# Kernel tuning notes

Measured on AMD Instinct MI355X. Metric: run time of the kernel, lower is better.

Reference implementation:

```python
"""Hybrid parallel-branch decoder trunk: DEPTH layers, each with four gated token-mixing branches and a conv-gated MLP.

Per layer (pre-norm residual):
  h = RMSNorm(x)
  one combined input projection h @ W_in, columns partitioned among:
    A  forgetting attention (FoX): softmax(q.k/sqrt(d) + F_t - F_s), F = cumsum(log sigmoid(forget logits)), QK-norm
    B  Griffin recurrent branch: causal conv(4) -> RG-LRU (associative scan) * gelu(gate branch)
    C  stick-breaking attention: A[t,s] = sigmoid(z_ts) * prod_{s<j<t} (1 - sigmoid(z_tj)), strictly causal
    M  cross-attention into 256 memory tokens (4 heads, QK-norm)
    G  four per-channel merge gates
  each branch -> its own (W_i -> D_MODEL) projection; mixed = sum_i sigmoid(G_i) * branch_i
  x += mixed @ W_out
  x += W_down( silu(causal_conv3(RMSNorm(x) @ W_gate)) * (RMSNorm(x) @ W_val) )

Inputs:  x (BATCH, SEQ, D_MODEL) float32, mem (BATCH, 256, D_MODEL) float32, per-layer parameters stacked on a leading DEPTH axis.
Output:  (BATCH, SEQ, D_MODEL).
"""
import jax, jax.numpy as jnp
from jax import lax

D_MODEL = 1024
BATCH = 2
SEQ = 8192
DEPTH = 4

N_MEM = 256
HEAD_DIM = 64
FOX_HEADS = D_MODEL // HEAD_DIM
FOX_W = FOX_HEADS * HEAD_DIM
SB_HEADS = D_MODEL // HEAD_DIM
SB_W = SB_HEADS * HEAD_DIM
LRU_W = D_MODEL
LRU_BLOCKS = D_MODEL // HEAD_DIM
LRU_BW = LRU_W // LRU_BLOCKS
LRU_CONV = 4
LRU_C = 8.0
MEM_HEADS = 4
MEM_HD = D_MODEL // MEM_HEADS
MEM_W = MEM_HEADS * MEM_HD
N_BRANCH = 4
BRANCH_W = D_MODEL
D_FF = ((8 * D_MODEL // 3 + 255) // 256) * 256
FFN_CONV = 3
Q_BLOCK = 128
EPS = 1e-6
N_IN = 3 * FOX_W + FOX_HEADS + 2 * LRU_W + 3 * SB_W + MEM_W + N_BRANCH * D_MODEL


def _column_slices():
    widths = (("fox_q", FOX_W), ("fox_k", FOX_W), ("fox_v", FOX_W), ("fox_f", FOX_HEADS),
              ("lru_x", LRU_W), ("lru_g", LRU_W),
              ("sb_q", SB_W), ("sb_k", SB_W), ("sb_v", SB_W),
              ("mem_q", MEM_W), ("gates", N_BRANCH * D_MODEL))
    out, start = {}, 0
    for name, w in widths:
        out[name] = (start, start + w)
        start += w
    return out


def _rms(x, g):
    x32 = x.astype(jnp.float32)
    y = x32 * lax.rsqrt(jnp.mean(x32 * x32, axis=-1, keepdims=True) + EPS)
    return (y * g.astype(jnp.float32)).astype(x.dtype)


def _causal_dwconv(x, w, b):
    k, s = w.shape[0], x.shape[1]
    xp = jnp.pad(x, ((0, 0), (k - 1, 0), (0, 0)))
    out = b
    for i in range(k):
        out = out + xp[:, i:i + s] * w[i]
    return out


def _heads(t, n):
    b, s, _ = t.shape
    return t.reshape(b, s, n, -1).transpose(0, 2, 1, 3)


def _merge_heads(t):
    b, h, s, d = t.shape
    return t.transpose(0, 2, 1, 3).reshape(b, s, h * d)


def _fox_attention(q, k, v, log_f):
    b, h, s, d = q.shape
    nb = s // Q_BLOCK
    scale = d ** -0.5
    cum_f = jnp.cumsum(log_f, axis=-1)
    q_blk = q.reshape(b, h, nb, Q_BLOCK, d).transpose(2, 0, 1, 3, 4)
    f_blk = cum_f.reshape(b, h, nb, Q_BLOCK).transpose(2, 0, 1, 3)
    k_pos = jnp.arange(s)

    def block(args):
        qi, fi, bi = args
        q_pos = bi * Q_BLOCK + jnp.arange(Q_BLOCK)
        logits = jnp.einsum('bhqd,bhkd->bhqk', qi, k) * scale + (fi[..., :, None] - cum_f[..., None, :])
        logits = jnp.where(k_pos[None, :] <= q_pos[:, None], logits, -jnp.inf)
        p = jax.nn.softmax(logits, axis=-1)
        return jnp.einsum('bhqk,bhkd->bhqd', p, v)

    out = lax.map(block, (q_blk, f_blk, jnp.arange(nb)))
    return out.transpose(1, 2, 0, 3, 4).reshape(b, h, s, d)


def _stick_breaking_attention(q, k, v):
    b, h, s, d = q.shape
    nb = s // Q_BLOCK
    scale = d ** -0.5
    q_blk = q.reshape(b, h, nb, Q_BLOCK, d).transpose(2, 0, 1, 3, 4)
    k_pos = jnp.arange(s)

    def block(args):
        qi, bi = args
        q_pos = bi * Q_BLOCK + jnp.arange(Q_BLOCK)
        causal = k_pos[None, :] < q_pos[:, None]
        z = jnp.einsum('bhqd,bhkd->bhqk', qi, k) * scale
        log_1m_beta = jnp.where(causal, jax.nn.log_sigmoid(-z), 0.0)
        excl = lax.cumsum(log_1m_beta, axis=3, reverse=True) - log_1m_beta
        weights = jnp.where(causal, jnp.exp(jax.nn.log_sigmoid(z) + excl), 0.0)
        return jnp.einsum('bhqk,bhkd->bhqd', weights, v)

    out = lax.map(block, (q_blk, jnp.arange(nb)))
    return out.transpose(1, 2, 0, 3, 4).reshape(b, h, s, d)


def _mem_attention(q, k, v):
    scale = q.shape[-1] ** -0.5
    p = jax.nn.softmax(jnp.einsum('bhsd,bhmd->bhsm', q, k) * scale, axis=-1)
    return jnp.einsum('bhsm,bhmd->bhsd', p, v)


def _rg_lru_branch(x, gate, conv_w, conv_b, w_a, b_a, w_x, b_x, lam):
    b, s, w = x.shape
    xc = _causal_dwconv(x, conv_w, conv_b).astype(jnp.float32)
    xg = xc.reshape(b, s, LRU_BLOCKS, LRU_BW)
    r = jax.nn.sigmoid(jnp.einsum('bsnd,nde->bsne', xg, w_a).reshape(b, s, w) + b_a)
    i = jax.nn.sigmoid(jnp.einsum('bsnd,nde->bsne', xg, w_x).reshape(b, s, w) + b_x)
    log_a = -LRU_C * r * jax.nn.softplus(-lam)
    a = jnp.exp(log_a)
    u = jnp.sqrt(-jnp.expm1(2.0 * log_a)) * (i * xc)

    def combine(c1, c2):
        a1, h1 = c1
        a2, h2 = c2
        return a1 * a2, a2 * h1 + h2

    _, hs = lax.associative_scan(combine, (a, u), axis=1)
    return hs * jax.nn.gelu(gate.astype(jnp.float32))


def setup_inputs(seed: int = 0) -> dict:
    key = jax.random.key(seed)
    ks = jax.random.split(key, 32)
    f32 = jnp.float32

    def nrm(k, shape, scale):
        return jax.random.normal(k, shape, f32) * scale

    def gain(k, shape):
        return 1.0 + 0.02 * jax.random.normal(k, shape, f32)

    res_scale = (2 * DEPTH) ** -0.5
    u = jax.random.uniform(ks[12], (DEPTH, LRU_W), f32, 0.9, 0.999)
    sig = u ** (1.0 / LRU_C)
    lru_lambda = jnp.log(sig) - jnp.log1p(-sig)
    return {
        "x": nrm(ks[0], (BATCH, SEQ, D_MODEL), 1.0),
        "mem": nrm(ks[1], (BATCH, N_MEM, D_MODEL), 1.0),
        "attn_norm_g": gain(ks[2], (DEPTH, D_MODEL)),
        "mem_norm_g": gain(ks[3], (DEPTH, D_MODEL)),
        "w_in": nrm(ks[4], (DEPTH, D_MODEL, N_IN), D_MODEL ** -0.5),
        "b_forget": jax.random.uniform(ks[5], (DEPTH, FOX_HEADS), f32, 2.0, 6.0),
        "fox_q_norm_g": gain(ks[6], (DEPTH, HEAD_DIM)),
        "fox_k_norm_g": gain(ks[7], (DEPTH, HEAD_DIM)),
        "lru_conv_w": nrm(ks[8], (DEPTH, LRU_CONV, LRU_W), LRU_CONV ** -0.5),
        "lru_conv_b": nrm(ks[9], (DEPTH, LRU_W), 0.01),
        "lru_w_a": nrm(ks[10], (DEPTH, LRU_BLOCKS, LRU_BW, LRU_BW), LRU_BW ** -0.5),
        "lru_b_a": nrm(ks[11], (DEPTH, LRU_W), 0.01),
        "lru_w_x": nrm(ks[13], (DEPTH, LRU_BLOCKS, LRU_BW, LRU_BW), LRU_BW ** -0.5),
        "lru_b_x": nrm(ks[14], (DEPTH, LRU_W), 0.01),
        "lru_lambda": lru_lambda,
        "w_mem_kv": nrm(ks[15], (DEPTH, D_MODEL, 2 * MEM_W), D_MODEL ** -0.5),
        "mem_q_norm_g": gain(ks[16], (DEPTH, MEM_HD)),
        "mem_k_norm_g": gain(ks[17], (DEPTH, MEM_HD)),
        "b_gate": nrm(ks[18], (DEPTH, N_BRANCH, D_MODEL), 0.01),
        "w_branch": nrm(ks[19], (DEPTH, N_BRANCH, BRANCH_W, D_MODEL), BRANCH_W ** -0.5),
        "w_out": nrm(ks[20], (DEPTH, D_MODEL, D_MODEL), D_MODEL ** -0.5 * res_scale),
        "ffn_norm_g": gain(ks[21], (DEPTH, D_MODEL)),
        "w_up": nrm(ks[22], (DEPTH, D_MODEL, 2 * D_FF), D_MODEL ** -0.5),
        "ffn_conv_w": nrm(ks[23], (DEPTH, FFN_CONV, D_FF), FFN_CONV ** -0.5),
        "ffn_conv_b": nrm(ks[24], (DEPTH, D_FF), 0.01),
        "w_down": nrm(ks[25], (DEPTH, D_FF, D_MODEL), D_FF ** -0.5 * res_scale),
    }


def reference(x, mem, attn_norm_g, mem_norm_g, w_in, b_forget, fox_q_norm_g, fox_k_norm_g,
              lru_conv_w, lru_conv_b, lru_w_a, lru_b_a, lru_w_x, lru_b_x, lru_lambda,
              w_mem_kv, mem_q_norm_g, mem_k_norm_g, b_gate, w_branch, w_out,
              ffn_norm_g, w_up, ffn_conv_w, ffn_conv_b, w_down):
    f32 = jnp.float32
    cols = _column_slices()
    b, s, _ = x.shape
    for l in range(DEPTH):
        h = _rms(x, attn_norm_g[l])
        w_l = w_in[l]

        def proj(name):
            lo, hi = cols[name]
            return h @ w_l[:, lo:hi]

        fq = _rms(_heads(proj("fox_q"), FOX_HEADS), fox_q_norm_g[l]).astype(f32)
        fk = _rms(_heads(proj("fox_k"), FOX_HEADS), fox_k_norm_g[l]).astype(f32)
        fv = _heads(proj("fox_v"), FOX_HEADS).astype(f32)
        log_f = jax.nn.log_sigmoid(proj("fox_f").astype(f32) + b_forget[l]).transpose(0, 2, 1)
        y_fox = _merge_heads(_fox_attention(fq, fk, fv, log_f))

        y_lru = _rg_lru_branch(proj("lru_x"), proj("lru_g"), lru_conv_w[l], lru_conv_b[l],
                               lru_w_a[l], lru_b_a[l], lru_w_x[l], lru_b_x[l], lru_lambda[l])

        sq = _heads(proj("sb_q"), SB_HEADS).astype(f32)
        sk = _heads(proj("sb_k"), SB_HEADS).astype(f32)
        sv = _heads(proj("sb_v"), SB_HEADS).astype(f32)
        y_sb = _merge_heads(_stick_breaking_attention(sq, sk, sv))

        mem_n = _rms(mem, mem_norm_g[l])
        w_kv = w_mem_kv[l]
        mk = _rms(_heads(mem_n @ w_kv[:, :MEM_W], MEM_HEADS), mem_k_norm_g[l]).astype(f32)
        mv = _heads(mem_n @ w_kv[:, MEM_W:], MEM_HEADS).astype(f32)
        mq = _rms(_heads(proj("mem_q"), MEM_HEADS), mem_q_norm_g[l]).astype(f32)
        y_mem = _merge_heads(_mem_attention(mq, mk, mv))

        branches = jnp.stack([y_fox, y_lru, y_sb, y_mem], axis=2).astype(x.dtype)
        gates = jax.nn.sigmoid(proj("gates").reshape(b, s, N_BRANCH, D_MODEL) + b_gate[l])
        projected = jnp.einsum('bsnc,ncd->bsnd', branches, w_branch[l])
        mixed = jnp.sum(gates * projected, axis=2)
        x = x + mixed @ w_out[l]

        h2 = _rms(x, ffn_norm_g[l])
        w_u = w_up[l]
        gate_pre = _causal_dwconv(h2 @ w_u[:, :D_FF], ffn_conv_w[l], ffn_conv_b[l])
        val = h2 @ w_u[:, D_FF:]
        x = x + (jax.nn.silu(gate_pre) * val) @ w_down[l]
    return x
```

## Files before the change

kernel.hip:

```cpp
#include <hip/hip_runtime.h>
#include <cstdio>
#include <cstdint>
#include <hip/hip_cooperative_groups.h>

typedef unsigned short bf16_t;
constexpr int BATCH = 2, SEQ = 8192, DM = 1024, DEPTH = 4, T = BATCH * SEQ;
constexpr int NMEM = 256, NIN = 13328, DFF = 2816;
constexpr float EPS = 1e-6f;
constexpr float LOG2E = 1.4426950408889634f;
constexpr float C2 = 0.125f * LOG2E;
constexpr float SB_THR = -104.0f;

__device__ __forceinline__ float bf2f(bf16_t b) { return __uint_as_float(((unsigned)b) << 16); }
__device__ __forceinline__ bf16_t f2bf(float f) { unsigned u = __float_as_uint(f); return (bf16_t)((u + 0x7fffu + ((u >> 16) & 1u)) >> 16); }
__device__ __forceinline__ float bfr(float f) { return bf2f(f2bf(f)); }
__device__ __forceinline__ float wave_sum(float v) {
#pragma unroll
    for (int o = 1; o < 64; o <<= 1) v += __shfl_xor(v, o);
    return v;
}
__device__ __forceinline__ float softplusf(float x) { return fmaxf(x, 0.f) + log1pf(__expf(-fabsf(x))); }
__device__ __forceinline__ float logsigmoidf(float x) { return -softplusf(-x); }
__device__ __forceinline__ float sigmoidf_(float x) { return 1.f / (1.f + __expf(-x)); }
__device__ __forceinline__ float gelu_tanh(float x) { const float u = 0.7978845608028654f * (x + 0.044715f * x * x * x); return 0.5f * x * (1.f + tanhf(u)); }
// ... 943 lines not shown
        uint2 o; o.x = pk2(v[j][0], v[j][1]); o.y = pk2(v[j][2], v[j][3]); ((uint2*)hrow)[lane + 64 * j] = o; }
    if (do_logf) {
        float p[16];
#pragma unroll
        for (int h = 0; h < 16; ++h) { float a = 0.f;
#pragma unroll
            for (int j = 0; j < 4; ++j) { const f32x4 w = *(const LAS f32x4*)(WfT + h * 1024 + (lane + 64 * j) * 4); a += (v[j][0] * w[0] + v[j][1] * w[1]) + (v[j][2] * w[2] + v[j][3] * w[3]); }
            p[h] = a; if ((h & 3) == 3) __builtin_amdgcn_sched_barrier(0); }
        const bool b5 = lane & 32, b4 = lane & 16, b3 = lane & 8, b2 = lane & 4;
        float q8[8], q4[4], q2[2];
#pragma unroll
        for (int i = 0; i < 8; ++i) { const float send = b5 ? p[i] : p[i + 8], keep = b5 ? p[i + 8] : p[i]; q8[i] = keep + __shfl_xor(send, 32); }
#pragma unroll
        for (int i = 0; i < 4; ++i) { const float send = b4 ? q8[i] : q8[i + 4], keep = b4 ? q8[i + 4] : q8[i]; q4[i] = keep + __shfl_xor(send, 16); }
#pragma unroll
        for (int i = 0; i < 2; ++i) { const float send = b3 ? q4[i] : q4[i + 2], keep = b3 ? q4[i + 2] : q4[i]; q2[i] = keep + __shfl_xor(send, 8); }
        float q1 = (b2 ? q2[1] : q2[0]) + __shfl_xor(b2 ? q2[0] : q2[1], 4);
        q1 += __shfl_xor(q1, 2); q1 += __shfl_xor(q1, 1);
        const int h = (b5 ? 8 : 0) + (b4 ? 4 : 0) + (b3 ? 2 : 0) + (b2 ? 1 : 0);
        if ((lane & 3) == 0) { const int b = row / SEQ, t = row % SEQ; LOGF[((size_t)b * 16 + h) * SEQ + t] = logsigmoidf(q1 + bfg[h]); }
    }
}
__device__ __forceinline__ void norm_rows(const float* __restrict__ x, int nrows, int gw, int NGW, const float* __restrict__ g, bf16_t* __restrict__ H, const LAS float* WfT, bool do_logf, const float* __restrict__ bfg, float* __restrict__ LOGF, int lane) {
    f32x4 nx[4];
    if (gw < nrows) {
#pragma unroll
        for (int j = 0; j < 4; ++j) nx[j] = ((const f32x4*)(x + (size_t)gw * DM))[lane + 64 * j]; }
    for (int m = gw; m < nrows; m += NGW) {
        f32x4 v[4];
#pragma unroll
        for (int j = 0; j < 4; ++j) v[j] = nx[j];
        if (m + NGW < nrows) {
#pragma unroll
            for (int j = 0; j < 4; ++j) nx[j] = ((const f32x4*)(x + (size_t)(m + NGW) * DM))[lane + 64 * j]; }
        norm_row(v, g, H + (size_t)m * DM, WfT, do_logf, bfg, LOGF, m, lane);
    }
}
__device__ __forceinline__ void headnorm64_row(bf16_t* row, const float* __restrict__ g, float scale, int lane) {
    u32x4* p = (u32x4*)row + lane * 2; u32x4 a = p[0], b = p[1];
    float v[16] = {blo(a.x), bhi(a.x), blo(a.y), bhi(a.y), blo(a.z), bhi(a.z), blo(a.w), bhi(a.w), blo(b.x), bhi(b.x), blo(b.y), bhi(b.y), blo(b.z), bhi(b.z), blo(b.w), bhi(b.w)};
    float ss = 0.f;
#pragma unroll
    for (int i = 0; i < 16; ++i) ss += v[i] * v[i];
    ss += __shfl_xor(ss, 1); ss += __shfl_xor(ss, 2);
    const float rstd = rsqrtf(ss * (1.f / 64.f) + EPS) * scale; const f32x4* gp = (const f32x4*)(g + (lane & 3) * 16);
#pragma unroll
    for (int i = 0; i < 4; ++i) { const f32x4 gg = gp[i]; v[4 * i] *= rstd * gg[0]; v[4 * i + 1] *= rstd * gg[1]; v[4 * i + 2] *= rstd * gg[2]; v[4 * i + 3] *= rstd * gg[3]; }
    a.x = pk2(v[0], v[1]); a.y = pk2(v[2], v[3]); a.z = pk2(v[4], v[5]); a.w = pk2(v[6], v[7]); b.x = pk2(v[8], v[9]); b.y = pk2(v[10], v[11]); b.z = pk2(v[12], v[13]); b.w = pk2(v[14], v[15]);
    p[0] = a; p[1] = b;
}
__device__ __forceinline__ void cumsum_block(const float* __restrict__ src, float* __restrict__ dst, LAS float* part, int tid) {
    const int lane = tid & 63, wave = tid >> 6; const f32x4* s4 = (const f32x4*)(src + tid * 16); float v[16]; float s = 0.f;
#pragma unroll
    for (int i = 0; i < 4; ++i) { const f32x4 x = s4[i]; s += x[0]; v[4 * i] = s; s += x[1]; v[4 * i + 1] = s; s += x[2]; v[4 * i + 2] = s; s += x[3]; v[4 * i + 3] = s; }
    float incl = s;
#pragma unroll
    for (int o = 1; o < 64; o <<= 1) { const float t_ = __shfl_up(incl, o); if (lane >= o) incl += t_; }
    __syncthreads();
    if (lane == 63) part[wave] = incl;
    __syncthreads();
    float off = incl - s;
    for (int w = 0; w < wave; ++w) off += part[w];
    f32x4* d4 = (f32x4*)(dst + tid * 16);
#pragma unroll
    for (int i = 0; i < 4; ++i) d4[i] = (f32x4){off + v[4 * i], off + v[4 * i + 1], off + v[4 * i + 2], off + v[4 * i + 3]};
}

__device__ __forceinline__ float neg_expm1_small(float x) {
    const float p = -x * (1.f + x * (0.5f + x * (0.16666667f + x * (0.041666668f + x * (0.0083333338f + x * 0.0013888889f)))));
    return x > -0.25f ? p : 1.f - __expf(x);
}
constexpr int LRU_XCB = 0, LRU_WT = 9216, LRU_R = LRU_WT + 18432, LRU_SEG = LRU_R + 33792;
template <bool FINAL> __device__ __forceinline__ void lru_load(int it, int n, const bf16_t* __restrict__ LX, const bf16_t* __restrict__ LG, float (&xw)[11], float (&gl)[8], int tid) {
    const int b = it >> 11, c = (it >> 4) & 127, e = tid & 63, tg = tid >> 6, ch = n * 64 + e, t0 = c * 64 + tg * 8;
#pragma unroll
    for (int j = 0; j < 11; ++j) { const int t = t0 + j - 3; xw[j] = t >= 0 ? bf2f(LX[((size_t)b * SEQ + t) * DM + ch]) : 0.f; }
    if (FINAL) {
#pragma unroll
        for (int j = 0; j < 8; ++j) gl[j] = bf2f(LG[((size_t)b * SEQ + t0 + j) * DM + ch]); }
}
template <bool FINAL> __device__ __forceinline__ void lru_item(int b, int c, int n, const float (&xw)[11], const float (&gl)[8], bf16_t* __restrict__ YL,
        const float w0, const float w1, const float w2, const float w3, const float bc, const float bA, const float bX,
        const float spl, float* APROD, float* HEND, LAS unsigned char* lds, int tid, int kseg) {
    const int e = tid & 63, tg = tid >> 6, ch = n * 64 + e, lane = e, wv = tg;
    LAS float* R = (LAS float*)(lds + LRU_R);
    LAS float* segP = (LAS float*)(lds + LRU_SEG);
    LAS float* segH = segP + 512, *carP = segH + 512 + (b * 8) * 64, *carH = carP + 1024;
    const int t0 = c * 64 + tg * 8; const size_t row0 = (size_t)b * SEQ + t0;
    float xc[8];
#pragma unroll
    for (int j = 0; j < 8; ++j) { xc[j] = bc + w3 * xw[j + 3] + w2 * xw[j + 2] + w1 * xw[j + 1] + w0 * xw[j]; *(LAS bf16_t*)(lds + LRU_XCB + (tg * 8 + j) * 144 + e * 2) = f2bf(xc[j]); }
    LDS_BAR();
    { const int th = wv & 1, cb = wv >> 1, r32 = lane & 31, hi = lane >> 5; f32x16_t acc = {};
#pragma unroll
        for (int ks = 0; ks < 4; ++ks) { const bf16x8_t af = *(const LAS bf16x8_t*)(lds + LRU_XCB + (32 * th + r32) * 144 + (16 * ks + 8 * hi) * 2), bfr = *(const LAS bf16x8_t*)(lds + LRU_WT + (32 * cb + r32) * 144 + (16 * ks + 8 * hi) * 2);
            acc = __builtin_amdgcn_mfma_f32_32x32x16_bf16(af, bfr, acc, 0, 0, 0); }
#pragma unroll
        for (int r = 0; r < 16; ++r) R[(32 * th + (r & 3) + 8 * (r >> 2) + 4 * hi) * 132 + 32 * cb + r32] = acc[r]; }
    LDS_BAR();
    float av[8], uv[8]; float P = 1.f, Hh = 0.f;
#pragma unroll
    for (int j = 0; j < 8; ++j) { const float ra = bA + R[(tg * 8 + j) * 132 + e], ri = bX + R[(tg * 8 + j) * 132 + 64 + e];
        const float rr = fast_sigmoid(ra), ii = fast_sigmoid(ri); const float la = -8.f * rr * spl; av[j] = __expf(la); uv[j] = __builtin_amdgcn_sqrtf(neg_expm1_small(2.f * la)) * (ii * xc[j]);
        Hh = av[j] * Hh + uv[j]; P *= av[j]; }
    segP[tg * 64 + e] = P; segH[tg * 64 + e] = Hh;
    LDS_BAR();
    if (FINAL) {
        float h = 0.f;
        for (int s = 0; s <= kseg; ++s) h = carP[s * 64 + e] * h + carH[s * 64 + e];
        for (int t2 = 0; t2 < tg; ++t2) h = segP[t2 * 64 + e] * h + segH[t2 * 64 + e];
#pragma unroll
        for (int j = 0; j < 8; ++j) { h = av[j] * h + uv[j]; YL[(row0 + j) * DM + ch] = f2bf(h * fast_gelu(gl[j])); }
    } else if (tg == 7) {
        float h = 0.f, p = 1.f;
#pragma unroll
        for (int s = 0; s < 8; ++s) { h = segP[s * 64 + e] * h + segH[s * 64 + e]; p *= segP[s * 64 + e]; }
        const size_t si = ((size_t)b * 128 + c) * DM + ch; APROD[si] = p; HEND[si] = h;
    }
}
template <bool FINAL> __device__ __forceinline__ void lru_pass(int l, int bx, int G, const float* const* in, const bf16_t* LX, const bf16_t* LG, bf16_t* YL, float* APROD, float* HEND, LAS unsigned char* lds, int tid) {
    const int n = bx & 15, e = tid & 63, ch = n * 64 + e;
    { const float* wa = in[10] + (size_t)l * 65536 + (size_t)n * 4096; const float* wx = in[12] + (size_t)l * 65536 + (size_t)n * 4096;
        for (int i = tid; i < 8192; i += MEGA_THREADS) { const int mat = i >> 12, d = (i >> 6) & 63, ee = i & 63; *(LAS bf16_t*)(lds + LRU_WT + (mat * 64 + ee) * 144 + d * 2) = f2bf(mat ? wx[i & 4095] : wa[i & 4095]); } }
    const float* cw = in[8] + (size_t)l * 4 * DM; const float w0 = cw[ch], w1 = cw[DM + ch], w2 = cw[2 * DM + ch], w3 = cw[3 * DM + ch], bc = in[9][l * DM + ch];
    const float bA = in[11][l * DM + ch], bX = in[13][l * DM + ch], spl = softplusf(-in[14][l * DM + ch]);
    if (FINAL) {
        const int c0 = bx >> 4, tg = tid >> 6; LAS float* carP = (LAS float*)(lds + LRU_SEG) + 1024, *carH = carP + 1024;
#pragma unroll
        for (int b = 0; b < 2; ++b) { const int lo = tg == 0 ? 0 : c0 + 16 * (tg - 1), hi = c0 + 16 * tg; float A[16], Hc[16];
#pragma unroll
            for (int i = 0; i < 16; ++i) { const int cc = lo + i; const bool ok = cc < hi; const size_t si = ((size_t)b * 128 + (ok ? cc : 0)) * DM + ch; A[i] = ok ? APROD[si] : 1.f; Hc[i] = ok ? HEND[si] : 0.f; }
            float cp = 1.f, chh = 0.f;
#pragma unroll
            for (int i = 0; i < 16; ++i) { chh = A[i] * chh + Hc[i]; cp *= A[i]; }
            carP[(b * 8 + tg) * 64 + e] = cp; carH[(b * 8 + tg) * 64 + e] = chh; }
    }
    float xwn[11], gln[8];
#pragma unroll
    for (int j = 0; j < 8; ++j) gln[j] = 0.f;
    lru_load<FINAL>(bx, n, LX, LG, xwn, gln, tid);
    __syncthreads();
    for (int it = bx; it < 4096; it += G) {
        float xw[11], gl[8];
#pragma unroll
        for (int j = 0; j < 11; ++j) xw[j] = xwn[j];
#pragma unroll
        for (int j = 0; j < 8; ++j) gl[j] = gln[j];
        if (it + G < 4096) lru_load<FINAL>(it + G, n, LX, LG, xwn, gln, tid);
        lru_item<FINAL>(it >> 11, (it >> 4) & 127, n, xw, gl, YL, w0, w1, w2, w3, bc, bA, bX, spl, APROD, HEND, lds, tid, ((it >> 4) & 127) >> 4);
    }
    __syncthreads();
}

__device__ __forceinline__ void sb_wave(int b, int h, int qw0, const bf16_t* Q, const bf16_t* __restrict__ K, const bf16_t* __restrict__ V, bf16_t* O, LAS unsigned char* vl, int lane) {
    const int r32 = lane & 31, hi = lane >> 5; const size_t rowbase = (size_t)b * SEQ;
    const bf16_t* Qw = Q + (rowbase + qw0) * DM + h * 64;
    bf16x8_t qr[4];
#pragma unroll
    for (int d0 = 0; d0 < 4; ++d0) qr[d0] = *(const bf16x8_t*)(Qw + (size_t)r32 * DM + d0 * 16 + hi * 8);
    const bf16_t* Kh = K + rowbase * DM + h * 64; const bf16_t* Vh = V + rowbase * DM + h * 64;
    f32x16_t o0 = {}, o1 = {}; float R = 0.f; const int qabs = qw0 + r32;
    int kt = qw0 >> 5;
    bf16x8_t kf[4]; u32x4 vr[4];
#define SB_LOAD(KF, VR, kt_) do { _Pragma("unroll") for (int d0 = 0; d0 < 4; ++d0) KF[d0] = *(const bf16x8_t*)(Kh + (size_t)((kt_) * 32 + r32) * DM + d0 * 16 + hi * 8); \
        _Pragma("unroll") for (int it = 0; it < 4; ++it) { const int chunk = lane + 64 * it; VR[it] = *(const u32x4*)(Vh + (size_t)((kt_) * 32 + (chunk >> 3)) * DM + (chunk & 7) * 8); } } while (0)
    SB_LOAD(kf, vr, kt);
    const unsigned vbase = (unsigned)(size_t)vl;
    for (;;) {
        bf16x8_t kn[4]; u32x4 vn[4]; const bool more = kt > 0;
        if (more) SB_LOAD(kn, vn, kt - 1); else {
#pragma unroll
            for (int i = 0; i < 4; ++i) { kn[i] = kf[i]; vn[i] = vr[i]; } }
        f32x16_t st = {};
#pragma unroll
        for (int d0 = 0; d0 < 4; ++d0) st = __builtin_amdgcn_mfma_f32_32x32x16_bf16(kf[d0], qr[d0], st, 0, 0, 0);
#pragma unroll
        for (int it = 0; it < 4; ++it) { const int chunk = lane + 64 * it, row = chunk >> 3, c16 = chunk & 7; *(LAS u32x4*)(vl + (c16 >> 2) * 2048 + row * 64 + (c16 & 3) * 16) = vr[it]; }
        float l1[16], lb[16]; bool val[16];
#pragma unroll
        for (int r = 0; r < 16; ++r) { const int kv = kt * 32 + (r & 3) + 8 * (r >> 2) + 4 * hi; val[r] = kv < qabs; const float z = st[r] * 0.125f; const float sp = fast_softplus(z); l1[r] = val[r] ? -sp : 0.f; lb[r] = z - sp; }
        float w[16]; float tail = 0.f;
#pragma unroll
        for (int g = 3; g >= 0; --g) { const float qs = (l1[4 * g] + l1[4 * g + 1]) + (l1[4 * g + 2] + l1[4 * g + 3]); const float pq = __shfl_xor(qs, 32);
            const float after = tail + (hi == 0 ? pq : 0.f) + R; tail += qs + pq;
            const float e2 = l1[4 * g + 3], e1 = e2 + l1[4 * g + 2], e0 = e1 + l1[4 * g + 1];
            w[4 * g + 3] = val[4 * g + 3] ? __expf(lb[4 * g + 3] + after) : 0.f; w[4 * g + 2] = val[4 * g + 2] ? __expf(lb[4 * g + 2] + after + e2) : 0.f;
            w[4 * g + 1] = val[4 * g + 1] ? __expf(lb[4 * g + 1] + after + e1) : 0.f; w[4 * g] = val[4 * g] ? __expf(lb[4 * g] + after + e0) : 0.f; }
        R += tail;
        u32x4 p0, p1; p0.x = attn_body::cvtpk_s(w[0], w[1]); p0.y = attn_body::cvtpk_s(w[2], w[3]); p0.z = attn_body::cvtpk_s(w[4], w[5]); p0.w = attn_body::cvtpk_s(w[6], w[7]);
        p1.x = attn_body::cvtpk_s(w[8], w[9]); p1.y = attn_body::cvtpk_s(w[10], w[11]); p1.z = attn_body::cvtpk_s(w[12], w[13]); p1.w = attn_body::cvtpk_s(w[14], w[15]);
        const bf16x8_t pa0 = __builtin_bit_cast(bf16x8_t, p0), pa1 = __builtin_bit_cast(bf16x8_t, p1);
        const attn_body::lds_cptr vp = (attn_body::lds_cptr)vl + (4 * hi + ((lane & 15) >> 2)) * 64 + ((lane >> 4) & 1) * 32 + (lane & 3) * 8;
#define SB_VF(d0, s) ({ const attn_body::s16x4 lo_ = attn_body::vtr(vp + (d0) * 2048 + (s) * 1024), hi_ = attn_body::vtr(vp + (d0) * 2048 + (s) * 1024 + 512); \
            (bf16x8_t){lo_[0], lo_[1], lo_[2], lo_[3], hi_[0], hi_[1], hi_[2], hi_[3]}; })
        o0 = __builtin_amdgcn_mfma_f32_32x32x16_bf16(pa0, SB_VF(0, 0), o0, 0, 0, 0);
        o1 = __builtin_amdgcn_mfma_f32_32x32x16_bf16(pa0, SB_VF(1, 0), o1, 0, 0, 0);
        o0 = __builtin_amdgcn_mfma_f32_32x32x16_bf16(pa1, SB_VF(0, 1), o0, 0, 0, 0);
        o1 = __builtin_amdgcn_mfma_f32_32x32x16_bf16(pa1, SB_VF(1, 1), o1, 0, 0, 0);
        if (!more) break;
        if (__all(R < SB_THR)) break;
#pragma unroll
        for (int i = 0; i < 4; ++i) { kf[i] = kn[i]; vr[i] = vn[i]; }
        --kt;
    }
#undef SB_LOAD
#undef SB_VF
    (void)vbase;
    bf16_t* Ow = O + (rowbase + qw0) * DM + h * 64;
#pragma unroll
    for (int r = 0; r < 16; ++r) { const int q = (r & 3) + 8 * (r >> 2) + 4 * hi; Ow[(size_t)q * DM + r32] = f2bf(o0[r]); Ow[(size_t)q * DM + 32 + r32] = f2bf(o1[r]); }
}

#ifndef DBG_NOLOGF
#define DBG_NOLOGF 0
#endif
#ifndef EN_FOX
#define EN_FOX 1
#endif
#ifndef EN_SB
#define EN_SB 1
#endif
#ifndef EN_LRU
#define EN_LRU 1
#endif
#ifndef EN_GEMM
#define EN_GEMM 1
#endif
#ifndef EN_THIN
#define EN_THIN 1
#endif
enum { SUB_CONV = 1, SUB_NORM = 2, SUB_HEADNORM = 4, SUB_CUMSUM = 8, SUB_LRU = 16, SUB_SB = 32, SUB_MEM = 64, SUB_FOX = 128, SUB_ALL = 255 };
constexpr int N_PRO = 3, N_PER_LAYER = 10, N_PHASES = N_PRO + DEPTH * N_PER_LAYER;
struct MArgs { Ptrs P; int ph_lo, ph_hi, sub, pad; };

__global__ void __launch_bounds__(MEGA_THREADS, 2) mega(MArgs a) {
    extern __shared__ __attribute__((aligned(16))) unsigned char lds_raw[];
    LAS unsigned char* lds = (LAS unsigned char*)lds_raw;
    cg::grid_group grid = cg::this_grid();
    { volatile LAS unsigned* st0 = (volatile LAS unsigned*)(lds + XB_LDS_OFF); if (threadIdx.x == 0) { st0[0] = 0u; st0[1] = 0u; } __syncthreads();
      if (a.ph_hi - a.ph_lo > 2) (void)xcd_barrier_post((unsigned*)(a.P.ws + WS_BAR), st0); }
    for (int ph = a.ph_lo; ph < a.ph_hi; ++ph) {
    int tid = threadIdx.x; asm volatile("" : "+v"(tid));
    const int lane = tid & 63, wave = __builtin_amdgcn_readfirstlane(tid >> 6);
    int zs = 0; asm volatile("" : "+s"(zs));
    const int G = gridDim.x + zs, bx = blockIdx.x + zs, sub = a.sub + zs, vcu = (G % 8 == 0) ? (bx % 8) * (G / 8) + bx / 8 : bx;
    const int gw = vcu * NWV + wave, NGW = G * NWV;
    unsigned char* ws = a.P.ws + zs; const float* const* in = a.P.in + zs; float* out = a.P.out + zs;
    bf16_t* H = (bf16_t*)(ws + WS_H); bf16_t* PROJ = (bf16_t*)(ws + WS_PROJ); bf16_t* GATES = (bf16_t*)(ws + WS_GATES); bf16_t* Eb = (bf16_t*)(ws + WS_E);
    bf16_t *FQ = PROJ, *FK = PROJ + (size_t)T * DM, *FV = PROJ + 2 * (size_t)T * DM, *LX = PROJ + 3 * (size_t)T * DM, *LG = PROJ + 4 * (size_t)T * DM, *SQ = PROJ + 5 * (size_t)T * DM,
           *SK = PROJ + 6 * (size_t)T * DM, *SV = PROJ + 7 * (size_t)T * DM, *MQ = PROJ + 8 * (size_t)T * DM;
    bf16_t* YL = (bf16_t*)(ws + WS_YL);
    float *LOGF = (float*)(ws + WS_LOGF), *FB = (float*)(ws + WS_FB), *MQSS = (float*)(ws + WS_MQSS), *ESUM = (float*)(ws + WS_ESUM), *CB = (float*)(ws + WS_CB);
    bf16_t* MEMN = (bf16_t*)(ws + WS_MEMN); float* MEMRAW = (float*)(ws + WS_MEMRAW); bf16_t *MK = (bf16_t*)(ws + WS_MK), *MVT = (bf16_t*)(ws + WS_MVT);
    float *APROD = (float*)(ws + WS_LRU), *HEND = APROD + (size_t)BATCH * 128 * DM;
    bf16_t* WKVT = (bf16_t*)(ws + WS_WKVT);
    bf16_t *WIN_T = (bf16_t*)(ws + WS_WT + WT_IN), *WBR_T = (bf16_t*)(ws + WS_WT + WT_BR), *WOUT_T = (bf16_t*)(ws + WS_WT + WT_OUT), *WUP_T = (bf16_t*)(ws + WS_WT + WT_UP), *WDN_T = (bf16_t*)(ws + WS_WT + WT_DN);
    bf16_t *GV = (bf16_t*)(ws + WS_GV), *ACT = (bf16_t*)(ws + WS_ACT);

        if (ph < N_PRO) {
            if (ph == 0) {
                LAS float* scr = (LAS float*)(lds + wave * 8448);
                for (int it = gw; it < 4 * 1024; it += NGW) { const int l = it >> 10; tr_item(in[15] + (size_t)l * DM * 2048, 2048, WKVT + (size_t)l * 2048 * DM, DM, 64, scr, it & 1023, lane, 1, 0); }
                for (int l = 0; l < 4; ++l) norm_rows(in[1], 512, gw, NGW, in[3] + l * DM, MEMN + (size_t)l * 512 * DM, (const LAS float*)lds, false, nullptr, nullptr, lane);
            } else if (ph == 1) {
                LocOrder<LocMemKV> S; S.so.init(4 * 512, 2048, G, bx); S.loc = LocMemKV{(const char*)MEMN, (const char*)WKVT};
                if (EN_GEMM) pg8::gemm_phase<EpiF32, LocOrder<LocMemKV>, true, true>(lds, pg8::Gemm{DM, DM, DM}, S, EpiF32{MEMRAW, 2048, 0});
            } else {
                for (int m = gw; m < 4 * 512; m += NGW) { const int l = m >> 9, r = m & 511, b = r >> 8, mi = r & 255; const float* raw = MEMRAW + (size_t)m * 2048;
                    const f32x4 gk = *(const f32x4*)(in[17] + l * 256 + lane * 4), gq = *(const f32x4*)(in[16] + l * 256 + lane * 4); const f32x4 gg = gk * gq;
#pragma unroll
                    for (int h = 0; h < 4; ++h) { const f32x4 k = *(const f32x4*)(raw + h * 256 + lane * 4); const float ss = wave_sum((k[0] * k[0] + k[1] * k[1]) + (k[2] * k[2] + k[3] * k[3]));
                        const float rstd = rsqrtf(ss * (1.f / 256.f) + EPS); uint2 o; o.x = pk2(k[0] * rstd * gg[0], k[1] * rstd * gg[1]); o.y = pk2(k[2] * rstd * gg[2], k[3] * rstd * gg[3]);
                        *(uint2*)(MK + ((size_t)l * 512 + (size_t)b * 256 + mi) * DM + h * 256 + lane * 4) = o;
                        const f32x4 v = *(const f32x4*)(raw + 1024 + h * 256 + lane * 4); bf16_t* vt = MVT + (size_t)l * 512 * DM + (((size_t)b * 4 + h) * 256 + lane * 4) * 256 + mi;
                        vt[0] = f2bf(v[0]); vt[256] = f2bf(v[1]); vt[512] = f2bf(v[2]); vt[768] = f2bf(v[3]); }
                    if (r == 0) { float mx = fmaxf(fmaxf(fabsf(gg[0]), fabsf(gg[1])), fmaxf(fabsf(gg[2]), fabsf(gg[3])));
#pragma unroll
                        for (int o = 1; o < 64; o <<= 1) mx = fmaxf(mx, __shfl_xor(mx, o));
                        if (lane == 0) CB[l] = 16.f * mx; } }
            }
        } else {
            const int l = (ph - N_PRO) / N_PER_LAYER, sp = (ph - N_PRO) % N_PER_LAYER;
            const float* xcur = l == 0 ? in[0] : out;
            if (sp == 0) {
                if (sub & SUB_NORM) { LAS float* WfT = (LAS float*)lds; const float* wf = in[4] + (size_t)l * DM * NIN + 3072;
#pragma unroll 8
                    for (int i = tid; i < 16 * 1024; i += MEGA_THREADS) { const int k = i >> 4, h = i & 15; WfT[h * 1024 + k] = wf[(size_t)k * NIN + h]; } }
                __syncthreads();
                if (sub & SUB_CONV) { LAS float* scr = (LAS float*)(lds + 65536 + wave * 8448);
                    const float* win = in[4] + (size_t)l * DM * NIN;
                    for (int it = gw; it < 13440; it += NGW) { int r = it;
                        if (r < 1536) { tr_item(win, NIN, WIN_T, DM, 96, scr, r, lane, 1, 0); continue; } r -= 1536;
                        if (r < 5120) { tr_item(win + 3088, NIN, WIN_T + (size_t)3072 * DM, DM, 320, scr, r, lane, 1, 0); continue; } r -= 5120;
                        if (r < 2048) { const int i = r >> 9; tr_item(in[19] + ((size_t)l * 4 + i) * DM * DM, DM, WBR_T + (size_t)i * DM * DM, DM, 32, scr, r & 511, lane, 1, 0); continue; } r -= 2048;
                        if (r < 512) { tr_item(in[20] + (size_t)l * DM * DM, DM, WOUT_T, DM, 32, scr, r, lane, 1, 0); continue; } r -= 512;
                        if (r < 2816) { tr_item(in[22] + (size_t)l * DM * 2 * DFF, 2 * DFF, WUP_T, DM, 176, scr, r, lane, 1, 0); continue; } r -= 2816;
                        tr_item(in[25] + (size_t)l * DFF * DM, DM, WDN_T, DFF, 32, scr, r, lane, 1, 0); } }
                if (sub & SUB_NORM) norm_rows(xcur, T, gw, NGW, in[2] + l * DM, H, (const LAS float*)lds, !DBG_NOLOGF, in[5] + l * 16, LOGF, lane);
            } else if (sp == 1) {
                LocOrder<LocStd> S; S.so.init(T, 13312, G, bx); S.loc = LocStd{(const char*)H, (const char*)WIN_T, 256 * 1024 * 2, 256 * 1024 * 2};
                if (EN_GEMM) pg8::gemm_phase<EpiProj, LocOrder<LocStd>, true, true>(lds, pg8::Gemm{DM, DM, DM}, S, EpiProj{PROJ, GATES, MQSS});
            } else if (sp == 2) {
                if (sub & SUB_HEADNORM) { for (int m = gw; m < 2 * T; m += NGW) { if (m < T) headnorm64_row(FQ + (size_t)m * DM, in[6] + l * 64, C2, lane); else headnorm64_row(FK + (size_t)(m - T) * DM, in[7] + l * 64, 1.f, lane); } }
                if ((sub & SUB_CUMSUM) && bx < 32) cumsum_block(LOGF + (size_t)bx * SEQ, FB + (size_t)bx * SEQ, (LAS float*)lds, tid);
                __syncthreads();
                if (EN_LRU && (sub & SUB_LRU)) lru_pass<false>(l, bx, G, in, LX, LG, YL, APROD, HEND, lds, tid);
                if (EN_SB && (sub & SUB_SB)) for (int k = 0; k < 4; ++k) { const int bh = vcu >> 3, qb = (vcu & 7) * 4 + k; sb_wave(bh >> 4, bh & 15, qb * 256 + wave * 32, SQ, SK, SV, H, lds + wave * 4096, lane); }
                __syncthreads();
                if (sub & SUB_MEM) { LocOrder<LocMemS> S; S.so.init(T, 1024, G, bx); S.loc = LocMemS{(const char*)MQ, (const char*)(MK + (size_t)l * 512 * DM)};
                    if (EN_GEMM) pg8::gemm_phase<EpiSexp, LocOrder<LocMemS>, true, true>(lds, pg8::Gemm{DM, DM, 256 + zs}, S, EpiSexp{Eb, MQSS, ESUM, CB + l}); }
            } else if (sp == 3) {
                if (EN_FOX && (sub & SUB_FOX)) {
                    float gqm = fabsf(in[6][l * 64 + lane]), gkm = fabsf(in[7][l * 64 + lane]);
#pragma unroll
                    for (int o = 1; o < 64; o <<= 1) { gqm = fmaxf(gqm, __shfl_xor(gqm, o)); gkm = fmaxf(gkm, __shfl_xor(gkm, o)); }
                    const float thr = -(160.f + 2.f * C2 * 64.f * gqm * gkm);
                    const attn_body::AttnTensors AT{(const attn_body::bf16*)FQ, (const attn_body::bf16*)FK, (const attn_body::bf16*)FV, (attn_body::bf16*)SV, FB, thr, 0};
                    attn_body::QueueOrder S; S.ctr = (unsigned*)(ws + WS_QCTR) + (l * 8) * 64; S.xl = bx & 7; S.slot = (volatile LAS int*)(lds + XB_LDS_OFF + 16);
                    attn_body::attn_phase<attn_body::QueueOrder, 20>((char*)lds_raw, AT, S); }
                __syncthreads();
                if (EN_LRU && (sub & SUB_LRU)) lru_pass<true>(l, bx, G, in, LX, LG, YL, APROD, HEND, lds, tid);
                if (sub & SUB_MEM) { LocOrder<LocMemPV> S; S.so.init(T, 1024, G, bx); S.loc = LocMemPV{(const char*)Eb, (const char*)(MVT + (size_t)l * 512 * DM)};
                    if (EN_GEMM) pg8::gemm_phase<EpiMemPV, LocOrder<LocMemPV>, true, true>(lds, pg8::Gemm{DM, 256, 256 + zs}, S, EpiMemPV{MQ, ESUM}); }
            } else if (sp == 4) {
                BranchSched S; S.vcu = vcu; S.loc = LocBranch{(const char*)SV, (const char*)YL, (const char*)H, (const char*)MQ, (const char*)WBR_T};
                if (EN_GEMM) pg8::gemm_phase<EpiBranch, BranchSched, true, true>(lds, pg8::Gemm{DM, DM, DM}, S, EpiBranch{GATES, in[18] + (size_t)l * 4 * DM, (float*)(ws + WS_MIXF), (bf16_t*)(ws + WS_MIXED)});
            } else if (sp == 5) {
                LocOrder<LocStd> S; S.so.init(T, DM, G, bx); S.loc = LocStd{(const char*)(ws + WS_MIXED), (const char*)WOUT_T, 256 * 1024 * 2, 256 * 1024 * 2};
                if (EN_GEMM) pg8::gemm_phase<EpiResid, LocOrder<LocStd>, true, true>(lds, pg8::Gemm{DM, DM, DM}, S, EpiResid{xcur, out});
            } else if (sp == 6) {
                norm_rows(out, T, gw, NGW, in[21] + l * DM, H, (const LAS float*)lds, false, nullptr, nullptr, lane);
            } else if (sp == 7) {
                LocOrder<LocStd> S; S.so.init(T, 2 * DFF, G, bx); S.loc = LocStd{(const char*)H, (const char*)WUP_T, 256 * 1024 * 2, 256 * 1024 * 2};
                if (EN_GEMM) pg8::gemm_phase<EpiBf16P, LocOrder<LocStd>, true, true>(lds, pg8::Gemm{DM, DM, DM}, S, EpiBf16P{GV, 2 * DFF, 0});
            } else if (sp == 8) {
                const float* cw = in[23] + (size_t)l * 3 * DFF; const float* cbv = in[24] + l * DFF;
                for (int i = bx * MEGA_THREADS + tid; i < (T / 8) * (DFF / 8); i += G * MEGA_THREADS) { const int r0 = (i / (DFF / 8)) * 8, c = (i % (DFF / 8)) * 8, t0 = r0 % SEQ;
                    const bf16_t* gp = GV + (size_t)r0 * 2 * DFF + c; const u32x4 z4 = {0u, 0u, 0u, 0u};
                    const f32x4 wa0 = *(const f32x4*)(cw + c), wa1 = *(const f32x4*)(cw + c + 4), wb0 = *(const f32x4*)(cw + DFF + c), wb1 = *(const f32x4*)(cw + DFF + c + 4), wc0 = *(const f32x4*)(cw + 2 * DFF + c), wc1 = *(const f32x4*)(cw + 2 * DFF + c + 4);
                    const f32x4 bb0 = *(const f32x4*)(cbv + c), bb1 = *(const f32x4*)(cbv + c + 4);
                    u32x4 g2 = t0 >= 2 ? *(const u32x4*)(gp - 4 * DFF) : z4, g1 = t0 >= 1 ? *(const u32x4*)(gp - 2 * DFF) : z4;
                    u32x4 gg[8], vv[8];
#pragma unroll
                    for (int j = 0; j < 8; ++j) { gg[j] = *(const u32x4*)(gp + (size_t)j * 2 * DFF); vv[j] = *(const u32x4*)(gp + (size_t)j * 2 * DFF + DFF); }
#define ACT1(G0, G1, G2, VV, W0, W1, W2, BB) ({ const float pre_ = (BB) + (W2) * (G0) + (W1) * (G1) + (W0) * (G2); pre_ * fast_sigmoid(pre_) * (VV); })
#pragma unroll
                    for (int j = 0; j < 8; ++j) { const u32x4 g0 = gg[j], v_ = vv[j]; u32x4 o;
                        o.x = pk2(ACT1(blo(g0.x), blo(g1.x), blo(g2.x), blo(v_.x), wa0[0], wb0[0], wc0[0], bb0[0]), ACT1(bhi(g0.x), bhi(g1.x), bhi(g2.x), bhi(v_.x), wa0[1], wb0[1], wc0[1], bb0[1]));
                        o.y = pk2(ACT1(blo(g0.y), blo(g1.y), blo(g2.y), blo(v_.y), wa0[2], wb0[2], wc0[2], bb0[2]), ACT1(bhi(g0.y), bhi(g1.y), bhi(g2.y), bhi(v_.y), wa0[3], wb0[3], wc0[3], bb0[3]));
                        o.z = pk2(ACT1(blo(g0.z), blo(g1.z), blo(g2.z), blo(v_.z), wa1[0], wb1[0], wc1[0], bb1[0]), ACT1(bhi(g0.z), bhi(g1.z), bhi(g2.z), bhi(v_.z), wa1[1], wb1[1], wc1[1], bb1[1]));
                        o.w = pk2(ACT1(blo(g0.w), blo(g1.w), blo(g2.w), blo(v_.w), wa1[2], wb1[2], wc1[2], bb1[2]), ACT1(bhi(g0.w), bhi(g1.w), bhi(g2.w), bhi(v_.w), wa1[3], wb1[3], wc1[3], bb1[3]));
                        *(u32x4*)(ACT + (size_t)(r0 + j) * DFF + c) = o; g2 = g1; g1 = g0; }
#undef ACT1
                }
            } else {
                LocOrder<LocStd> S; S.so.init(T, DM, G, bx); S.loc = LocStd{(const char*)ACT, (const char*)WDN_T, 256 * DFF * 2, 256 * DFF * 2};
                if (EN_GEMM) pg8::gemm_phase<EpiResid, LocOrder<LocStd>, true, true>(lds, pg8::Gemm{DFF, DFF, DFF}, S, EpiResid{out, out});
            }
        }
        if (ph + 1 < a.ph_hi) {
            if (ph == a.ph_lo) grid.sync();
            else { XcdBarrier xb; xb.bar = (unsigned*)(ws + WS_BAR); xb.x = xb_xcc_id(); xb.st = (volatile LAS unsigned*)(lds + XB_LDS_OFF); xcd_barrier(xb); }
        }
    }
}
enum { C_PRO = 1, C_NORM = 2, C_WIN = 4, C_HN = 8, C_LRU = 16, C_SB = 32, C_MEM = 64, C_FOX = 128, C_BR = 256, C_WOUT = 512, C_NORM2 = 1024, C_UP = 2048, C_ACT = 4096, C_DOWN = 8192, C_ONE = 16384 };
#ifndef CFG
#define CFG 32767
#endif
#ifndef REPEAT_SP
#define REPEAT_SP (-1)
#define REPEAT_N 0
#define REPEAT_SUB 0
#endif
static int g_grid = 0;
static void launch_mega(const Ptrs& P, int lo, int hi, int sub, hipStream_t st, bool coop) {
    MArgs a{}; a.P = P; a.ph_lo = lo; a.ph_hi = hi; a.sub = sub; a.pad = 0;
    if (coop) { void* args[] = {&a}; const hipError_t e = hipLaunchCooperativeKernel((const void*)mega, dim3(g_grid), dim3(MEGA_THREADS), args, MEGA_LDS, st);
        if (e != hipSuccess) fprintf(stderr, "cooperative launch failed: %s (grid %d)\n", hipGetErrorString(e), g_grid); }
    else { hipLaunchKernelGGL(mega, dim3(g_grid), dim3(MEGA_THREADS), MEGA_LDS, st, a);
        if (REPEAT_N > 0 && hi == lo + 1 && lo >= N_PRO && (lo - N_PRO) % N_PER_LAYER == (REPEAT_SP)) { a.sub = (REPEAT_SUB); for (int r = 0; r < (REPEAT_N); ++r) hipLaunchKernelGGL(mega, dim3(g_grid), dim3(MEGA_THREADS), MEGA_LDS, st, a); } }
}
static void run_hybrid(const Ptrs& P, hipStream_t st) {
    unsigned char* ws = P.ws;
    bf16_t* H = (bf16_t*)(ws + WS_H);
    bf16_t* PR[9]; for (int i = 0; i < 9; ++i) PR[i] = (bf16_t*)(ws + WS_PROJ + i * SZ_ACT);
    bf16_t *FQ = PR[0], *FK = PR[1], *FV = PR[2], *LX = PR[3], *LG = PR[4], *SQ = PR[5], *SK = PR[6], *SV = PR[7], *MQ = PR[8];
    bf16_t* GATES = (bf16_t*)(ws + WS_GATES);
    bf16_t *YL = (bf16_t*)(ws + WS_YL), *YS = (bf16_t*)(ws + WS_YS), *YM = (bf16_t*)(ws + WS_YM), *YF = (bf16_t*)(ws + WS_YF);
    float *LOGF = (float*)(ws + WS_LOGF), *FB = (float*)(ws + WS_FB);
    bf16_t* MEMN = (bf16_t*)(ws + WS_MEMN); float* MEMRAW = (float*)(ws + WS_MEMRAW);
    bf16_t *MK = (bf16_t*)(ws + WS_MK), *MVT = (bf16_t*)(ws + WS_MVT);
    bf16_t *GV = (bf16_t*)(ws + WS_GV), *ACT = (bf16_t*)(ws + WS_ACT);
    const float* const* in = P.in;
    const int cfg = CFG;
    const bool anygemm = cfg & (C_WIN | C_BR | C_WOUT | C_UP | C_DOWN);
    if (cfg & C_PRO) { for (int p = 0; p < 3; ++p) launch_mega(P, p, p + 1, SUB_ALL, st, false); }
    else for (int l = 0; l < DEPTH; ++l) {
        n_rmsnorm<<<512 / 4, 256, 0, st>>>(in[1], in[3] + l * DM, MEMN + (size_t)l * 512 * DM, nullptr, nullptr, nullptr, 512);
        n_gemm<EStoreF32><<<dim3(2048 / 64, 512 / 64), 256, 0, st>>>(MEMN + (size_t)l * 512 * DM, in[15] + (size_t)l * DM * 2048, DM, 2048, DM, 0x7fffffff, EStoreF32{MEMRAW + (size_t)l * 512 * 2048, 2048, 0});
        n_memkv_post<<<512, 256, 0, st>>>(MEMRAW + (size_t)l * 512 * 2048, in[17] + l * 256, in[16] + l * 256, MK + (size_t)l * 512 * DM, MVT + (size_t)l * 512 * DM);
    }
    for (int l = 0; l < DEPTH; ++l) {
        const int p0 = N_PRO + l * N_PER_LAYER;
        const float* xcur = l == 0 ? in[0] : P.out;
        const float* win = in[4] + (size_t)l * DM * NIN;
        if (DBG_NOLOGF) n_rmsnorm<<<T / 4, 256, 0, st>>>(xcur, in[2] + l * DM, H, win + 3072, in[5] + l * 16, LOGF, T);
        { const int sub = (anygemm ? SUB_CONV : 0) | ((cfg & C_NORM) ? SUB_NORM : 0); if (sub) launch_mega(P, p0, p0 + 1, sub, st, false); }
        if (!(cfg & C_NORM)) n_rmsnorm<<<T / 4, 256, 0, st>>>(xcur, in[2] + l * DM, H, win + 3072, in[5] + l * 16, LOGF, T);
        if (cfg & C_WIN) launch_mega(P, p0 + 1, p0 + 2, SUB_ALL, st, false);
        else { for (int gI = 0; gI < 9; ++gI) { const int coff = gI < 3 ? gI * 1024 : gI * 1024 + 16;
                n_gemm<EStoreBf16><<<dim3(1024 / 64, T / 64), 256, 0, st>>>(H, win + coff, DM, NIN, DM, 0x7fffffff, EStoreBf16{PR[gI], DM, 0}); }
            n_gemm<EStoreBf16><<<dim3(4096 / 64, T / 64), 256, 0, st>>>(H, win + 9232, DM, NIN, DM, 0x7fffffff, EStoreBf16{GATES, 4096, 0}); }
        if (!(cfg & C_HN)) { n_headnorm<<<T * 16 / 256, 256, 0, st>>>(FQ, in[6] + l * 64, 64, C2); n_headnorm<<<T * 16 / 256, 256, 0, st>>>(FK, in[7] + l * 64, 64, 1.f); n_cumsum<<<32, 1024, 0, st>>>(LOGF, FB); }
        const int sub23 = ((cfg & C_HN) ? (SUB_HEADNORM | SUB_CUMSUM) : 0) | ((cfg & C_LRU) ? SUB_LRU : 0) | ((cfg & C_SB) ? SUB_SB : 0) | ((cfg & C_MEM) ? SUB_MEM : 0) | ((cfg & C_FOX) ? SUB_FOX : 0);
        if (sub23 & ~SUB_FOX) launch_mega(P, p0 + 2, p0 + 3, sub23, st, false);
        if (!(cfg & C_SB)) n_sb_attn<<<dim3(SEQ / 256, 32), 256, 0, st>>>(SQ, SK, SV, YS);
        if (!(cfg & C_LRU)) n_lru<<<32, 64, 0, st>>>(LX, LG, in[8] + (size_t)l * 4 * DM, in[9] + l * DM, in[10] + (size_t)l * 16 * 64 * 64, in[11] + l * DM, in[12] + (size_t)l * 16 * 64 * 64, in[13] + l * DM, in[14] + l * DM, YL);
        if (!(cfg & C_MEM)) n_mem_attn<<<T * 4, 256, 0, st>>>(MQ, MK + (size_t)l * 512 * DM, MVT + (size_t)l * 512 * DM, YM);
        if (sub23 & (SUB_FOX | SUB_LRU | SUB_MEM)) launch_mega(P, p0 + 3, p0 + 4, sub23, st, false);
        if (!(cfg & C_FOX)) n_fox_attn<<<dim3(SEQ / 256, 32), 256, 0, st>>>(FQ, FK, FV, FB, YF);
        if (cfg & C_BR) launch_mega(P, p0 + 4, p0 + 5, SUB_ALL, st, false);
        else { const bf16_t* Y[4] = {YF, YL, YS, YM};
            for (int i = 0; i < 4; ++i) n_gemm<EBranch><<<dim3(1024 / 64, T / 64), 256, 0, st>>>(Y[i], in[19] + ((size_t)l * 4 + i) * DM * DM, DM, DM, DM, 0x7fffffff, EBranch{GATES, in[18] + ((size_t)l * 4 + i) * DM, (float*)(ws + WS_MIXF), (bf16_t*)(ws + WS_MIXED), i, 0}); }
        if (cfg & C_WOUT) launch_mega(P, p0 + 5, p0 + 6, SUB_ALL, st, false);
        else n_gemm<EResid><<<dim3(1024 / 64, T / 64), 256, 0, st>>>((const bf16_t*)(ws + WS_MIXED), in[20] + (size_t)l * DM * DM, DM, DM, DM, 0x7fffffff, EResid{xcur, P.out});
        if (cfg & C_NORM2) launch_mega(P, p0 + 6, p0 + 7, SUB_ALL, st, false);
        else n_rmsnorm<<<T / 4, 256, 0, st>>>(P.out, in[21] + l * DM, H, nullptr, nullptr, nullptr, T);
        if (cfg & C_UP) launch_mega(P, p0 + 7, p0 + 8, SUB_ALL, st, false);
        else n_gemm<EStoreBf16><<<dim3(2 * DFF / 64, T / 64), 256, 0, st>>>(H, in[22] + (size_t)l * DM * 2 * DFF, DM, 2 * DFF, DM, 0x7fffffff, EStoreBf16{GV, 2 * DFF, 0});
        if (cfg & C_ACT) launch_mega(P, p0 + 8, p0 + 9, SUB_ALL, st, false);
        else n_act<<<(unsigned)(((size_t)T * DFF + 255) / 256), 256, 0, st>>>(GV, in[23] + (size_t)l * 3 * DFF, in[24] + l * DFF, ACT);
        if (cfg & C_DOWN) launch_mega(P, p0 + 9, p0 + 10, SUB_ALL, st, false);
        else n_gemm<EResid><<<dim3(1024 / 64, T / 64), 256, 0, st>>>(ACT, in[25] + (size_t)l * DFF * DM, DFF, DM, DFF, 0x7fffffff, EResid{P.out, P.out});
    }
}

extern "C" void kernel_launch(void* const* d_in, const int* in_sizes, int n_in, void* d_out, int out_size, void* d_ws, size_t ws_size, hipStream_t stream) {
    if (n_in != 26 || out_size != T * DM || ws_size < WS_NEED) { fprintf(stderr, "kernel_launch: unexpected sizes n_in %d out %d ws %zu (need %zu)\n", n_in, out_size, ws_size, (size_t)WS_NEED); return; }
    if (g_grid == 0) {
        int dev = 0, cus = 0, per_cu = 0;
        hipGetDevice(&dev); hipDeviceGetAttribute(&cus, hipDeviceAttributeMultiprocessorCount, dev);
        if (hipFuncSetAttribute((const void*)mega, hipFuncAttributeMaxDynamicSharedMemorySize, MEGA_LDS) != hipSuccess) fprintf(stderr, "kernel_launch: hipFuncSetAttribute failed\n");
        if (hipOccupancyMaxActiveBlocksPerMultiprocessor(&per_cu, (const void*)mega, MEGA_THREADS, MEGA_LDS) != hipSuccess || per_cu < 1) fprintf(stderr, "kernel_launch: occupancy query says %d\n", per_cu);
        (void)hipGetLastError();
        g_grid = cus;
        if (g_grid != 256) fprintf(stderr, "kernel_launch: %d CUs; the attention phase's static order assumes 256\n", g_grid);
    }
    Ptrs P{};
    for (int i = 0; i < 26; ++i) P.in[i] = (const float*)d_in[i];
    P.out = (float*)d_out; P.ws = (unsigned char*)d_ws;
    if ((CFG) & C_ONE) { (void)hipMemsetAsync((char*)d_ws + WS_BAR, 0, CTL_ZERO_BYTES, stream);
        launch_mega(P, 0, N_PHASES, SUB_ALL, stream, true); }
    else { (void)hipMemsetAsync((char*)d_ws + WS_BAR, 0, CTL_ZERO_BYTES, stream); run_hybrid(P, stream); }
}
```

Before: 7.533 ms.

## Stage shared stick-breaking K/V window in LDS across waves of a block

```diff
diff --git a/kernel.hip b/kernel.hip
--- a/kernel.hip
+++ b/kernel.hip
@@ -1119,7 +1119,9 @@
     __syncthreads();
 }
 
-__device__ __forceinline__ void sb_wave(int b, int h, int qw0, const bf16_t* Q, const bf16_t* __restrict__ K, const bf16_t* __restrict__ V, bf16_t* O, LAS unsigned char* vl, int lane) {
+constexpr int SB_WIN = 13, SB_KOFF = 0, SB_VOFF = SB_WIN * 32 * 144, SB_SCR = SB_VOFF + SB_WIN * 4096;
+static_assert(SB_SCR + 8 * 4096 <= MEGA_LDS - 64, "stick-breaking LDS map");
+__device__ __forceinline__ void sb_wave(int b, int h, int qw0, int kt_lo, const bf16_t* Q, const bf16_t* __restrict__ K, const bf16_t* __restrict__ V, bf16_t* O, LAS unsigned char* lds, int wave, int lane) {
     const int r32 = lane & 31, hi = lane >> 5; const size_t rowbase = (size_t)b * SEQ;
     const bf16_t* Qw = Q + (rowbase + qw0) * DM + h * 64;
     bf16x8_t qr[4];
@@ -1127,22 +1129,24 @@
     for (int d0 = 0; d0 < 4; ++d0) qr[d0] = *(const bf16x8_t*)(Qw + (size_t)r32 * DM + d0 * 16 + hi * 8);
     const bf16_t* Kh = K + rowbase * DM + h * 64; const bf16_t* Vh = V + rowbase * DM + h * 64;
     f32x16_t o0 = {}, o1 = {}; float R = 0.f; const int qabs = qw0 + r32;
-    int kt = qw0 >> 5;
-    bf16x8_t kf[4]; u32x4 vr[4];
-#define SB_LOAD(KF, VR, kt_) do { _Pragma("unroll") for (int d0 = 0; d0 < 4; ++d0) KF[d0] = *(const bf16x8_t*)(Kh + (size_t)((kt_) * 32 + r32) * DM + d0 * 16 + hi * 8); \
-        _Pragma("unroll") for (int it = 0; it < 4; ++it) { const int chunk = lane + 64 * it; VR[it] = *(const u32x4*)(Vh + (size_t)((kt_) * 32 + (chunk >> 3)) * DM + (chunk & 7) * 8); } } while (0)
-    SB_LOAD(kf, vr, kt);
-    const unsigned vbase = (unsigned)(size_t)vl;
-    for (;;) {
-        bf16x8_t kn[4]; u32x4 vn[4]; const bool more = kt > 0;
-        if (more) SB_LOAD(kn, vn, kt - 1); else {
-#pragma unroll
-            for (int i = 0; i < 4; ++i) { kn[i] = kf[i]; vn[i] = vr[i]; } }
+    LAS unsigned char* scr = lds + SB_SCR + wave * 4096;
+    for (int kt = qw0 >> 5; kt >= 0; --kt) {
+        bf16x8_t kf[4]; const LAS unsigned char* vl;
+        if (kt >= kt_lo) {
+#pragma unroll
+            for (int d0 = 0; d0 < 4; ++d0) kf[d0] = *(const LAS bf16x8_t*)(lds + SB_KOFF + ((kt - kt_lo) * 32 + r32) * 144 + d0 * 32 + hi * 16);
+            vl = lds + SB_VOFF + (kt - kt_lo) * 4096;
+        } else {
+#pragma unroll
+            for (int d0 = 0; d0 < 4; ++d0) kf[d0] = *(const bf16x8_t*)(Kh + (size_t)(kt * 32 + r32) * DM + d0 * 16 + hi * 8);
+#pragma unroll
+            for (int it = 0; it < 4; ++it) { const int chunk = lane + 64 * it, row = chunk >> 3, c16 = chunk & 7; const u32x4 vq = *(const u32x4*)(Vh + (size_t)(kt * 32 + row) * DM + c16 * 8);
+                *(LAS u32x4*)(scr + (c16 >> 2) * 2048 + row * 64 + (c16 & 3) * 16) = vq; }
+            vl = scr;
+        }
         f32x16_t st = {};
 #pragma unroll
         for (int d0 = 0; d0 < 4; ++d0) st = __builtin_amdgcn_mfma_f32_32x32x16_bf16(kf[d0], qr[d0], st, 0, 0, 0);
-#pragma unroll
-        for (int it = 0; it < 4; ++it) { const int chunk = lane + 64 * it, row = chunk >> 3, c16 = chunk & 7; *(LAS u32x4*)(vl + (c16 >> 2) * 2048 + row * 64 + (c16 & 3) * 16) = vr[it]; }
         float l1[16], lb[16]; bool val[16];
 #pragma unroll
         for (int r = 0; r < 16; ++r) { const int kv = kt * 32 + (r & 3) + 8 * (r >> 2) + 4 * hi; val[r] = kv < qabs; const float z = st[r] * 0.125f; const float sp = fast_softplus(z); l1[r] = val[r] ? -sp : 0.f; lb[r] = z - sp; }
@@ -1164,18 +1168,31 @@
         o1 = __builtin_amdgcn_mfma_f32_32x32x16_bf16(pa0, SB_VF(1, 0), o1, 0, 0, 0);
         o0 = __builtin_amdgcn_mfma_f32_32x32x16_bf16(pa1, SB_VF(0, 1), o0, 0, 0, 0);
         o1 = __builtin_amdgcn_mfma_f32_32x32x16_bf16(pa1, SB_VF(1, 1), o1, 0, 0, 0);
-        if (!more) break;
+#undef SB_VF
         if (__all(R < SB_THR)) break;
-#pragma unroll
-        for (int i = 0; i < 4; ++i) { kf[i] = kn[i]; vr[i] = vn[i]; }
-        --kt;
-    }
-#undef SB_LOAD
-#undef SB_VF
-    (void)vbase;
+    }
     bf16_t* Ow = O + (rowbase + qw0) * DM + h * 64;
 #pragma unroll
     for (int r = 0; r < 16; ++r) { const int q = (r & 3) + 8 * (r >> 2) + 4 * hi; Ow[(size_t)q * DM + r32] = f2bf(o0[r]); Ow[(size_t)q * DM + 32 + r32] = f2bf(o1[r]); }
+}
+__device__ __forceinline__ void sb_unit(int b, int h, int q0, const bf16_t* Q, const bf16_t* __restrict__ K, const bf16_t* __restrict__ V, bf16_t* O, LAS unsigned char* lds, int tid) {
+    const int lane = tid & 63, wave = __builtin_amdgcn_readfirstlane(tid >> 6);
+    const int kt_hi = (q0 >> 5) + 8, kt_lo = kt_hi - SB_WIN > 0 ? kt_hi - SB_WIN : 0, nch = (kt_hi - kt_lo) * 256;
+    const bf16_t* Kh = K + ((size_t)b * SEQ + kt_lo * 32) * DM + h * 64; const bf16_t* Vh = V + ((size_t)b * SEQ + kt_lo * 32) * DM + h * 64;
+#pragma unroll
+    for (int hb = 0; hb < 2; ++hb) {
+        u32x4 kq[4], vq[4];
+#pragma unroll
+        for (int i = 0; i < 4; ++i) { const int idx = tid + MEGA_THREADS * (4 * hb + i), row = idx >> 3, c16 = idx & 7;
+            if (idx < nch) { kq[i] = *(const u32x4*)(Kh + (size_t)row * DM + c16 * 8); vq[i] = *(const u32x4*)(Vh + (size_t)row * DM + c16 * 8); } }
+#pragma unroll
+        for (int i = 0; i < 4; ++i) { const int idx = tid + MEGA_THREADS * (4 * hb + i), row = idx >> 3, c16 = idx & 7;
+            if (idx < nch) { *(LAS u32x4*)(lds + SB_KOFF + row * 144 + c16 * 16) = kq[i];
+                *(LAS u32x4*)(lds + SB_VOFF + (row >> 5) * 4096 + (c16 >> 2) * 2048 + (row & 31) * 64 + (c16 & 3) * 16) = vq[i]; } }
+    }
+    __syncthreads();
+    sb_wave(b, h, q0 + wave * 32, kt_lo, Q, K, V, O, lds, wave, lane);
+    __syncthreads();
 }
 
 #ifndef DBG_NOLOGF
@@ -1272,7 +1289,9 @@
                 if ((sub & SUB_CUMSUM) && bx < 32) cumsum_block(LOGF + (size_t)bx * SEQ, FB + (size_t)bx * SEQ, (LAS float*)lds, tid);
                 __syncthreads();
                 if (EN_LRU && (sub & SUB_LRU)) lru_pass<false>(l, bx, G, in, LX, LG, YL, APROD, HEND, lds, tid);
-                if (EN_SB && (sub & SUB_SB)) for (int k = 0; k < 4; ++k) { const int bh = vcu >> 3, qb = (vcu & 7) * 4 + k; sb_wave(bh >> 4, bh & 15, qb * 256 + wave * 32, SQ, SK, SV, H, lds + wave * 4096, lane); }
+                if (EN_SB && (sub & SUB_SB))
+#pragma unroll 1
+                for (int k = 0; k < 4; ++k) { const int bh = vcu >> 3, qb = (vcu & 7) * 4 + k; sb_unit(bh >> 4, bh & 15, qb * 256, SQ, SK, SV, H, lds, tid); }
                 __syncthreads();
                 if (sub & SUB_MEM) { LocOrder<LocMemS> S; S.so.init(T, 1024, G, bx); S.loc = LocMemS{(const char*)MQ, (const char*)(MK + (size_t)l * 512 * DM)};
                     if (EN_GEMM) pg8::gemm_phase<EpiSexp, LocOrder<LocMemS>, true, true>(lds, pg8::Gemm{DM, DM, 256 + zs}, S, EpiSexp{Eb, MQSS, ESUM, CB + l}); }
```

Result: no change. 7.474 ms (-0.8%).
